# Kernel tuning notes

Measured on AMD Instinct MI355X. Metric: run time of the kernel, lower is better.

Reference implementation:

```python
import jax
import jax.numpy as jnp
from jax import lax

D_MODEL = 1024
BATCH = 2
SEQ = 16384
DEPTH = 2

GRID_W = 64
CTX_LEN = 256
Q_BLOCK = 128
WINDOW = 128
ROPE_BASE = 10000.0
EPS = 1e-6
NEG_INF = -1e30

MLA_HEADS = 8
MLA_NOPE = 64
MLA_ROPE = 32
MLA_V = 64
MLA_Q_RANK = 256
MLA_KV_RANK = 256

GQA_HEADS = 8
GQA_KV_HEADS = 2
GQA_DIM = 64

WIN_HEADS = 8
WIN_KV_HEADS = 2
WIN_DIM = 64

CONV_CH = 512
CONV_K = 3

AB_MIX = MLA_HEADS * MLA_V + GQA_HEADS * GQA_DIM
AB_SPLIT = (MLA_Q_RANK, MLA_KV_RANK, MLA_ROPE,
            GQA_HEADS * GQA_DIM, GQA_KV_HEADS * GQA_DIM, GQA_KV_HEADS * GQA_DIM,
            AB_MIX)
AB_IN = sum(AB_SPLIT)
CD_MIX = WIN_HEADS * WIN_DIM + CONV_CH
CD_SPLIT = (WIN_HEADS * WIN_DIM, WIN_KV_HEADS * WIN_DIM, WIN_KV_HEADS * WIN_DIM,
            CONV_CH, CONV_CH, CONV_CH, CD_MIX)
CD_IN = sum(CD_SPLIT)


def rmsnorm(x, gain=None):
    xf = x.astype(jnp.float32)
    y = xf * lax.rsqrt(jnp.mean(xf * xf, axis=-1, keepdims=True) + EPS)
    if gain is not None:
        y = y * gain.astype(jnp.float32)
    return y.astype(x.dtype)


def adaln(x, mod):
    shift, scale, gate = jnp.split(mod, 3, axis=-1)
    return rmsnorm(x) * (1.0 + scale) + shift, gate


def split_cols(t, sizes):
    out, off = [], 0
    for n in sizes:
        out.append(t[..., off:off + n])
        off += n
    return out


def grid_positions(n):
    rows = n // GRID_W
    row = jnp.repeat(jnp.arange(rows, dtype=jnp.float32), GRID_W)
    col = jnp.tile(jnp.arange(GRID_W, dtype=jnp.float32), rows)
    return row, col


def rope_1d(x, pos):
    half = x.shape[-1] // 2
    inv = ROPE_BASE ** (-jnp.arange(half, dtype=jnp.float32) / half)
    ang = pos[:, None] * inv[None, :]
    cos = jnp.cos(ang)[:, None, :].astype(x.dtype)
    sin = jnp.sin(ang)[:, None, :].astype(x.dtype)
    x1, x2 = x[..., :half], x[..., half:]
    return jnp.concatenate([x1 * cos - x2 * sin, x2 * cos + x1 * sin], axis=-1)


def axial_rope(x, row, col):
    half = x.shape[-1] // 2
    return jnp.concatenate([rope_1d(x[..., :half], row), rope_1d(x[..., half:], col)], axis=-1)


def rope_tail(x, rot_dim, row, col):
    return jnp.concatenate([x[..., :-rot_dim], axial_rope(x[..., -rot_dim:], row, col)], axis=-1)


def ctx_attention(q, k, v, sink=None):
    b, l, h, d = q.shape
    hk = k.shape[2]
    g = h // hk
    qg = q.reshape(b, l, hk, g, d)
    s = jnp.einsum('bqkgd,bnkd->bkgqn', qg, k, preferred_element_type=jnp.float32) * (d ** -0.5)
    if sink is not None:
        sk = jnp.broadcast_to(sink.reshape(hk, g).astype(jnp.float32)[None, :, :, None, None], (b, hk, g, l, 1))
        p = jax.nn.softmax(jnp.concatenate([s, sk], axis=-1), axis=-1)[..., :l]
    else:
        p = jax.nn.softmax(s, axis=-1)
    o = jnp.einsum('bkgqn,bnkd->bqkgd', p.astype(v.dtype), v)
    return o.reshape(b, l, h, v.shape[-1])


def joint_dense_attention(q, k, v, kc, vc):
    b, s, h, d = q.shape
    hk = k.shape[2]
    g = h // hk
    nb = s // Q_BLOCK
    kk = jnp.concatenate([kc, k], axis=1)
    vv = jnp.concatenate([vc, v], axis=1)
    qb = jnp.moveaxis(q.reshape(b, nb, Q_BLOCK, hk, g, d), 1, 0)

    def block(qi):
        sc = jnp.einsum('bqkgd,bnkd->bkgqn', qi, kk, preferred_element_type=jnp.float32) * (d ** -0.5)
        p = jax.nn.softmax(sc, axis=-1)
        return jnp.einsum('bkgqn,bnkd->bqkgd', p.astype(vv.dtype), vv)

    o = lax.map(block, qb)
    return jnp.moveaxis(o, 0, 1).reshape(b, s, h, v.shape[-1])


def joint_window_attention(q, k, v, kc, vc, sink):
    b, s, h, d = q.shape
    hk = k.shape[2]
    g = h // hk
    nb = s // Q_BLOCK
    l = kc.shape[1]
    pad = ((0, 0), (Q_BLOCK, Q_BLOCK), (0, 0), (0, 0))
    kp, vp = jnp.pad(k, pad), jnp.pad(v, pad)

    def bands(t):
        return jnp.concatenate(
            [t[:, j * Q_BLOCK: j * Q_BLOCK + s].reshape(b, nb, Q_BLOCK, hk, t.shape[-1]) for j in range(3)], axis=2)

    kb = jnp.moveaxis(bands(kp), 1, 0)
    vb = jnp.moveaxis(bands(vp), 1, 0)
    qb = jnp.moveaxis(q.reshape(b, nb, Q_BLOCK, hk, g, d), 1, 0)
    blk = jnp.arange(nb)[:, None, None] * Q_BLOCK
    qpos = blk + jnp.arange(Q_BLOCK)[None, :, None]
    kpos = blk - Q_BLOCK + jnp.arange(3 * Q_BLOCK)[None, None, :]
    mask = (jnp.abs(qpos - kpos) <= WINDOW) & (kpos >= 0) & (kpos < s)
    sink_l = sink.reshape(hk, g).astype(jnp.float32)
    scale = d ** -0.5

    def block(args):
        qi, ki, vi, mi = args
        s_loc = jnp.einsum('bqkgd,bmkd->bkgqm', qi, ki, preferred_element_type=jnp.float32) * scale
        s_loc = jnp.where(mi[None, None, None], s_loc, NEG_INF)
        s_ctx = jnp.einsum('bqkgd,blkd->bkgql', qi, kc, preferred_element_type=jnp.float32) * scale
        s_snk = jnp.broadcast_to(sink_l[None, :, :, None, None], (b, hk, g, Q_BLOCK, 1))
        p = jax.nn.softmax(jnp.concatenate([s_ctx, s_loc, s_snk], axis=-1), axis=-1)
        return (jnp.einsum('bkgql,blkd->bqkgd', p[..., :l].astype(vc.dtype), vc)
                + jnp.einsum('bkgqm,bmkd->bqkgd', p[..., l:l + 3 * Q_BLOCK].astype(vi.dtype), vi))

    o = lax.map(block, (qb, kb, vb, mask))
    return jnp.moveaxis(o, 0, 1).reshape(b, s, h, v.shape[-1])


def short_conv(u, w):
    ch = u.shape[-1]
    return lax.conv_general_dilated(u, w[:, None, :].astype(u.dtype), window_strides=(1,),
                                    padding=((CONV_K // 2, CONV_K // 2),),
                                    dimension_numbers=('NWC', 'WIO', 'NWC'), feature_group_count=ch)


def heads_ab(pp, cq_gain, ckv_gain, w_uq, w_ukv, q_gain, k_gain, qg_gain, kg_gain):
    cq, ckv, kr, gq, gk, gv, gate = split_cols(pp, AB_SPLIT)
    lead = pp.shape[:-1]
    qa = (rmsnorm(cq, cq_gain) @ w_uq).reshape(lead + (MLA_HEADS, MLA_NOPE + MLA_ROPE))
    kv = (rmsnorm(ckv, ckv_gain) @ w_ukv).reshape(lead + (MLA_HEADS, MLA_NOPE + MLA_V))
    kr_h = jnp.broadcast_to(kr[..., None, :], lead + (MLA_HEADS, MLA_ROPE))
    ka = jnp.concatenate([kv[..., :MLA_NOPE], kr_h], axis=-1)
    va = kv[..., MLA_NOPE:]
    qb = rmsnorm(gq.reshape(lead + (GQA_HEADS, GQA_DIM)), qg_gain)
    kb = rmsnorm(gk.reshape(lead + (GQA_KV_HEADS, GQA_DIM)), kg_gain)
    vb = gv.reshape(lead + (GQA_KV_HEADS, GQA_DIM))
    return rmsnorm(qa, q_gain), rmsnorm(ka, k_gain), va, qb, kb, vb, gate


def ab_layer(x, xc, mod, mod_c, w_in, w_out, cq_gain, ckv_gain, w_uq, w_ukv, q_gain, k_gain,
             qg_gain, kg_gain, row, col, update_ctx):
    b, s, _ = x.shape
    h, gate = adaln(x, mod)
    hc, gate_c = adaln(xc, mod_c)
    wts = (cq_gain, ckv_gain, w_uq, w_ukv, q_gain, k_gain, qg_gain, kg_gain)
    qa, ka, va, qb, kb, vb, g = heads_ab(h @ w_in, *wts)
    qac, kac, vac, qbc, kbc, vbc, gc = heads_ab(hc @ w_in, *wts)
    qa, ka = rope_tail(qa, MLA_ROPE, row, col), rope_tail(ka, MLA_ROPE, row, col)
    qb, kb = axial_rope(qb, row, col), axial_rope(kb, row, col)
    oa = joint_dense_attention(qa, ka, va, kac, vac).reshape(b, s, -1)
    ob = joint_dense_attention(qb, kb, vb, kbc, vbc).reshape(b, s, -1)
    mix = jnp.concatenate([oa, ob], axis=-1) * jax.nn.silu(g)
    x = x + gate * (mix @ w_out)
    if update_ctx:
        l = xc.shape[1]
        oac = ctx_attention(qac, kac, vac).reshape(b, l, -1)
        obc = ctx_attention(qbc, kbc, vbc).reshape(b, l, -1)
        mixc = jnp.concatenate([oac, obc], axis=-1) * jax.nn.silu(gc)
        xc = xc + gate_c * (mixc @ w_out)
    return x, xc


def heads_cd(pp, q_gain, k_gain):
    pq, pk, pv, gb, gcc, gh, gate = split_cols(pp, CD_SPLIT)
    lead = pp.shape[:-1]
    q = rmsnorm(pq.reshape(lead + (WIN_HEADS, WIN_DIM)), q_gain)
    k = rmsnorm(pk.reshape(lead + (WIN_KV_HEADS, WIN_DIM)), k_gain)
    v = pv.reshape(lead + (WIN_KV_HEADS, WIN_DIM))
    return q, k, v, gb, gcc, gh, gate


def cd_layer(x, xc, mod, mod_c, w_in, w_out, q_gain, k_gain, sink, conv_w, row, col, update_ctx):
    b, s, _ = x.shape
    h, gate = adaln(x, mod)
    hc, gate_c = adaln(xc, mod_c)
    q, k, v, gb, gcv, gh, g = heads_cd(h @ w_in, q_gain, k_gain)
    qc, kc, vc, gbc, gcvc, ghc, gc = heads_cd(hc @ w_in, q_gain, k_gain)
    q, k = axial_rope(q, row, col), axial_rope(k, row, col)
    oc = joint_window_attention(q, k, v, kc, vc, sink).reshape(b, s, -1)
    od = gb * short_conv(gcv * gh, conv_w)
    mix = jnp.concatenate([oc, od], axis=-1) * jax.nn.silu(g)
    x = x + gate * (mix @ w_out)
    if update_ctx:
        l = xc.shape[1]
        occ = ctx_attention(qc, kc, vc, sink).reshape(b, l, -1)
        odc = gbc * short_conv(gcvc * ghc, conv_w)
        mixc = jnp.concatenate([occ, odc], axis=-1) * jax.nn.silu(gc)
        xc = xc + gate_c * (mixc @ w_out)
    return x, xc


def setup_inputs(seed: int = 0) -> dict:
    key = jax.random.key(seed)
    ks = iter(jax.random.split(key, 32))
    f32 = jnp.float32
    n_ab = (DEPTH + 1) // 2
    n_cd = DEPTH // 2

    def nrm(shape, scale):
        return jax.random.normal(next(ks), shape, f32) * scale

    def gain(shape):
        return 1.0 + 0.1 * jax.random.normal(next(ks), shape, f32)

    return {
        'x': nrm((BATCH, SEQ, D_MODEL), 1.0),
        'c': nrm((BATCH, D_MODEL), 1.0),
        'ctx': nrm((BATCH, CTX_LEN, D_MODEL), 1.0),
        'c_ctx': nrm((D_MODEL,), 1.0),
        'mod_w': nrm((DEPTH, D_MODEL, 3 * D_MODEL), D_MODEL ** -0.5),
        'mod_b': nrm((DEPTH, 3 * D_MODEL), 0.02),
        'ab_w_in': nrm((n_ab, D_MODEL, AB_IN), D_MODEL ** -0.5),
        'ab_w_out': nrm((n_ab, AB_MIX, D_MODEL), AB_MIX ** -0.5),
        'mla_cq_gain': gain((n_ab, MLA_Q_RANK)),
        'mla_ckv_gain': gain((n_ab, MLA_KV_RANK)),
        'mla_w_uq': nrm((n_ab, MLA_Q_RANK, MLA_HEADS * (MLA_NOPE + MLA_ROPE)), MLA_Q_RANK ** -0.5),
        'mla_w_ukv': nrm((n_ab, MLA_KV_RANK, MLA_HEADS * (MLA_NOPE + MLA_V)), MLA_KV_RANK ** -0.5),
        'mla_q_gain': gain((n_ab, MLA_NOPE + MLA_ROPE)),
        'mla_k_gain': gain((n_ab, MLA_NOPE + MLA_ROPE)),
        'gqa_q_gain': gain((n_ab, GQA_DIM)),
        'gqa_k_gain': gain((n_ab, GQA_DIM)),
        'cd_w_in': nrm((n_cd, D_MODEL, CD_IN), D_MODEL ** -0.5),
        'cd_w_out': nrm((n_cd, CD_MIX, D_MODEL), CD_MIX ** -0.5),
        'win_q_gain': gain((n_cd, WIN_DIM)),
        'win_k_gain': gain((n_cd, WIN_DIM)),
        'win_sink': nrm((n_cd, WIN_HEADS), 0.5),
        'conv_w': nrm((n_cd, CONV_K, CONV_CH), CONV_K ** -0.5),
    }


def reference(x, c, ctx, c_ctx, mod_w, mod_b, ab_w_in, ab_w_out, mla_cq_gain, mla_ckv_gain,
              mla_w_uq, mla_w_ukv, mla_q_gain, mla_k_gain, gqa_q_gain, gqa_k_gain,
              cd_w_in, cd_w_out, win_q_gain, win_k_gain, win_sink, conv_w):
    n = x.shape[1]
    row, col = grid_positions(n)
    sc = jax.nn.silu(c)
    scc = jax.nn.silu(c_ctx)
    xc = ctx
# ... rest of the reference not shown
```

## Files before the change

### kernel.hip

```cpp
#include <hip/hip_runtime.h>
#include <hip/hip_cooperative_groups.h>
#include <cstdio>
#include <cstdint>
namespace cg = cooperative_groups;

typedef unsigned short u16;
using bf16x8 = __attribute__((ext_vector_type(8))) short;
using s16x4  = __attribute__((ext_vector_type(4))) short;
using f32x16 = __attribute__((ext_vector_type(16))) float;
using u32x4  = __attribute__((ext_vector_type(4))) unsigned;
using u32x2  = __attribute__((ext_vector_type(2))) unsigned;

constexpr int NB = 2, SEQ = 16384, DM = 1024, CL = 256;
constexpr int NLAT = NB * SEQ;
constexpr int NROW = NLAT + NB * CL;
constexpr int KVLEN = CL + SEQ;
constexpr int KV2LEN = KVLEN + 128;
constexpr int LD_AB = 2432, LD_CD = 3328;
constexpr float EPS = 1e-6f;
constexpr float QS_A = 0.14724461f;
constexpr float QS_B = 0.18033688f;
constexpr float LOG2E = 1.4426950408889634f;

constexpr size_t OFF_MODV      = 0;
// ... 375 lines not shown
    for (int k = 0; k < 2; ++k) rope_cs(pos, invM[k], !isctx, cM[k], sM[k]);
    const u16* pp = PP + (size_t)r * LD_AB;
    const u32x2 wq = *(const u32x2*)(pp + lane * 4), wk = *(const u32x2*)(pp + 256 + lane * 4);
    float s1 = bflo(wq[0]) * bflo(wq[0]) + bfhi(wq[0]) * bfhi(wq[0]) + bflo(wq[1]) * bflo(wq[1]) + bfhi(wq[1]) * bfhi(wq[1]);
    float s2 = bflo(wk[0]) * bflo(wk[0]) + bfhi(wk[0]) * bfhi(wk[0]) + bflo(wk[1]) * bflo(wk[1]) + bfhi(wk[1]) * bfhi(wk[1]);
    s1 = wave_sum(s1); s2 = wave_sum(s2);
    const float rstd_cq = rsqrtf(s1 * (1.f / 256) + EPS), rstd_ckv = rsqrtf(s2 * (1.f / 256) + EPS);
    { const u16* qa = QAR + (size_t)r * 768 + h * 96;
      const u32x4 nv = *(const u32x4*)(qa + 8 * t); const unsigned w1 = *(const unsigned*)(qa + 64 + rb), w2 = *(const unsigned*)(qa + 64 + rb + 8);
      float n[8] = {bflo(nv[0]) * rstd_cq, bfhi(nv[0]) * rstd_cq, bflo(nv[1]) * rstd_cq, bfhi(nv[1]) * rstd_cq, bflo(nv[2]) * rstd_cq, bfhi(nv[2]) * rstd_cq, bflo(nv[3]) * rstd_cq, bfhi(nv[3]) * rstd_cq};
      u16* dq = isctx ? QCA + ((size_t)(b * 8 + h) * CL + s) * 96 : QA + ((size_t)(b * 8 + h) * SEQ + s) * 96;
      head96(n, bflo(w1) * rstd_cq, bfhi(w1) * rstd_cq, bflo(w2) * rstd_cq, bfhi(w2) * rstd_cq, dq, t, rb, qgn, qgr, cM, sM, QS_A); }
    { const u16* kv = KVR + (size_t)r * 1024 + h * 128;
      const u32x4 nv = *(const u32x4*)(kv + 8 * t), vv = *(const u32x4*)(kv + 64 + 8 * t);
      const unsigned w1 = *(const unsigned*)(pp + 512 + rb), w2 = *(const unsigned*)(pp + 512 + rb + 8);
      float n[8] = {bflo(nv[0]) * rstd_ckv, bfhi(nv[0]) * rstd_ckv, bflo(nv[1]) * rstd_ckv, bfhi(nv[1]) * rstd_ckv, bflo(nv[2]) * rstd_ckv, bfhi(nv[2]) * rstd_ckv, bflo(nv[3]) * rstd_ckv, bfhi(nv[3]) * rstd_ckv};
      const size_t kr = (size_t)(b * 8 + h) * KVLEN + kpos;
      head96(n, bflo(w1), bfhi(w1), bflo(w2), bfhi(w2), KA + kr * 96, t, rb, kgn, kgr, cM, sM, 1.f);
      const u32x4 vo = {cvtpk(bflo(vv[0]) * rstd_ckv, bfhi(vv[0]) * rstd_ckv), cvtpk(bflo(vv[1]) * rstd_ckv, bfhi(vv[1]) * rstd_ckv),
                        cvtpk(bflo(vv[2]) * rstd_ckv, bfhi(vv[2]) * rstd_ckv), cvtpk(bflo(vv[3]) * rstd_ckv, bfhi(vv[3]) * rstd_ckv)};
      *(u32x4*)(VA + kr * 64 + 8 * t) = vo; }
    { u16* dg = isctx ? QCB + ((size_t)(b * 8 + h) * CL + s) * 64 : QB + ((size_t)(b * 8 + h) * SEQ + s) * 64;
      head64(pp + 544 + h * 64, dg, gb, gqg, cG, sG, QS_B); }
    if (h < 2) {
      const size_t kr = (size_t)(b * 2 + h) * KVLEN + kpos;
      head64(pp + 1056 + h * 64, KB + kr * 64, gb, gkg, cG, sG, 1.f);
      *(u32x4*)(VB + kr * 64 + 8 * t) = *(const u32x4*)(pp + 1184 + h * 64 + 8 * t);
    }
  }
}

__device__ void finalize1(const Params& p) {
  const int tid = opaque_tid(), lane = tid & 63, gw = blockIdx.x * 8 + (tid >> 6), nw = gridDim.x * 8;
  const int h = lane >> 3, t = lane & 7;
  char* ws = p.ws;
  const u16* PP = (const u16*)(ws + OFF_PP);
  u16* Q2 = (u16*)(ws + OFF_Q2); u16* K2 = (u16*)(ws + OFF_K2); u16* V2 = (u16*)(ws + OFF_V2);
  u16* MIX = (u16*)(ws + OFF_H);
  const int gb = t < 4 ? 4 * t : 32 + 4 * (t - 4);
  float qg[8], kg[8], invG[4];
#pragma unroll
  for (int e = 0; e < 8; ++e) { const int d = gb + (e & 3) + (e >> 2) * 16; qg[e] = p.win_q_gain[d]; kg[e] = p.win_k_gain[d]; }
#pragma unroll
  for (int e = 0; e < 4; ++e) invG[e] = exp2f(-(float)(4 * (t & 3) + e) * (13.287712379549449f / 16.f));
  float cw[3][8];
#pragma unroll
  for (int j = 0; j < 3; ++j)
#pragma unroll
    for (int e = 0; e < 8; ++e) cw[j][e] = p.conv_w[j * 512 + lane * 8 + e];
  for (int r = gw; r < NROW + 512; r += nw) {
    if (r >= NROW) {
      int slab = (r - NROW) >> 7, pr = (r - NROW) & 127;
      size_t kr = (size_t)slab * KV2LEN + KVLEN + pr;
      K2[kr * 64 + lane] = 0; V2[kr * 64 + lane] = 0;
      continue;
    }
    const bool isctx = r >= NLAT;
    int b, s, kpos; float pos = 0.f;
    if (!isctx) { b = r >> 14; s = r & 16383; kpos = CL + s; pos = t < 4 ? (float)(s >> 6) : (float)(s & 63); }
    else { int rc = r - NLAT; b = rc >> 8; s = rc & 255; kpos = s; }
    float cG[4], sG[4];
#pragma unroll
    for (int e = 0; e < 4; ++e) rope_cs(pos, invG[e], !isctx, cG[e], sG[e]);
    const u16* pp = PP + (size_t)r * LD_CD;
    if (!isctx) head64(pp + h * 64, Q2 + ((size_t)(b * 8 + h) * SEQ + s) * 64, gb, qg, cG, sG, QS_B);
    if (h < 2) {
      const size_t kr = (size_t)(b * 2 + h) * KV2LEN + kpos;
      head64(pp + 512 + h * 64, K2 + kr * 64, gb, kg, cG, sG, 1.f);
      *(u32x4*)(V2 + kr * 64 + 8 * t) = *(const u32x4*)(pp + 640 + h * 64 + 8 * t);
    }
    if (!isctx) {
      const int c0 = lane * 8;
      float y[8];
#pragma unroll
      for (int e = 0; e < 8; ++e) y[e] = 0.f;
#pragma unroll
      for (int j = 0; j < 3; ++j) {
        const int sj = s + j - 1;
        if (sj >= 0 && sj < SEQ) {
          const u16* pj = pp + (ptrdiff_t)(j - 1) * LD_CD;
          u32x4 a = *(const u32x4*)(pj + 1280 + c0), bb = *(const u32x4*)(pj + 1792 + c0);
#pragma unroll
          for (int e = 0; e < 4; ++e) {
            y[2 * e]     += bflo(a[e]) * bflo(bb[e]) * cw[j][2 * e];
            y[2 * e + 1] += bfhi(a[e]) * bfhi(bb[e]) * cw[j][2 * e + 1];
          }
        }
      }
      u32x4 gbv = *(const u32x4*)(pp + 768 + c0), gt = *(const u32x4*)(pp + 2304 + 512 + c0);
      u32x4 o;
#pragma unroll
      for (int e = 0; e < 4; ++e) {
        float v0 = bflo(gbv[e]) * y[2 * e] * silu_f(bflo(gt[e]));
        float v1 = bfhi(gbv[e]) * y[2 * e + 1] * silu_f(bfhi(gt[e]));
        o[e] = cvtpk(v0, v1);
      }
      *(u32x4*)(MIX + (size_t)r * 1024 + 512 + c0) = o;
    }
  }
}

#define KSWZ(row, colB) ((row) * 272 + (colB))
__device__ __forceinline__ int v_st2(int k, int c) { const int kk = k; return ((kk >> 3) * 2 + (c >> 5)) * 512 + ((kk & 7) * 32 + (c & 31)) * 2; }
__device__ __forceinline__ int v_rd_base(int lane) { return ((lane & 3) << 3) | (((lane >> 2) & 3) << 6) | (((lane >> 4) & 1) << 5) | (((lane >> 5) & 1) << 8); }
constexpr int v_rd_off2(int d0, int ks, int half) { return d0 * 512 + ks * 2048 + half * 1024; }
template <int OFF> __device__ __forceinline__ s16x4 tr_read(int vb) {
  s16x4 r; asm volatile("ds_read_b64_tr_b16 %0, %1 offset:%2" : "=&v"(r) : "v"(vb), "i"(OFF) : "memory"); return r;
}
template <int D0> __device__ __forceinline__ void pv_one(f32x16& od, int vb, bf16x8 pa0, bf16x8 pa1, bf16x8 pa2, bf16x8 pa3) {
  const s16x4 l0 = tr_read<v_rd_off2(D0, 0, 0)>(vb), h0 = tr_read<v_rd_off2(D0, 0, 1)>(vb), l1 = tr_read<v_rd_off2(D0, 1, 0)>(vb), h1 = tr_read<v_rd_off2(D0, 1, 1)>(vb);
  const s16x4 l2 = tr_read<v_rd_off2(D0, 2, 0)>(vb), h2 = tr_read<v_rd_off2(D0, 2, 1)>(vb), l3 = tr_read<v_rd_off2(D0, 3, 0)>(vb), h3 = tr_read<v_rd_off2(D0, 3, 1)>(vb);
  asm volatile("s_waitcnt lgkmcnt(0)" ::: "memory"); SBAR();
#define PK(L, H) (bf16x8){L[0], L[1], L[2], L[3], H[0], H[1], H[2], H[3]}
  od = __builtin_amdgcn_mfma_f32_32x32x16_bf16(pa0, PK(l0, h0), od, 0, 0, 0);
  od = __builtin_amdgcn_mfma_f32_32x32x16_bf16(pa1, PK(l1, h1), od, 0, 0, 0);
  od = __builtin_amdgcn_mfma_f32_32x32x16_bf16(pa2, PK(l2, h2), od, 0, 0, 0);
  od = __builtin_amdgcn_mfma_f32_32x32x16_bf16(pa3, PK(l3, h3), od, 0, 0, 0);
#undef PK
}
__device__ __forceinline__ void pv_all(f32x16* o, int vb, bf16x8 pa0, bf16x8 pa1, bf16x8 pa2, bf16x8 pa3) {
  pv_one<0>(o[0], vb, pa0, pa1, pa2, pa3); pv_one<1>(o[1], vb, pa0, pa1, pa2, pa3);
}
__device__ __forceinline__ void pv_exp(f32x16* o, int vb, bf16x8 pa0, bf16x8 pa1, bf16x8 pa2, bf16x8 pa3, f32x16& n0, f32x16& n1) {
#define PK(L, H) (bf16x8){L[0], L[1], L[2], L[3], H[0], H[1], H[2], H[3]}
  { const s16x4 l0 = tr_read<v_rd_off2(0, 0, 0)>(vb), h0 = tr_read<v_rd_off2(0, 0, 1)>(vb), l1 = tr_read<v_rd_off2(0, 1, 0)>(vb), h1 = tr_read<v_rd_off2(0, 1, 1)>(vb);
    const s16x4 l2 = tr_read<v_rd_off2(0, 2, 0)>(vb), h2 = tr_read<v_rd_off2(0, 2, 1)>(vb), l3 = tr_read<v_rd_off2(0, 3, 0)>(vb), h3 = tr_read<v_rd_off2(0, 3, 1)>(vb);
#pragma unroll
    for (int r = 0; r < 8; ++r) n0[r] = __builtin_amdgcn_exp2f(n0[r]);
    asm volatile("s_waitcnt lgkmcnt(0)" ::: "memory"); SBAR();
    o[0] = __builtin_amdgcn_mfma_f32_32x32x16_bf16(pa0, PK(l0, h0), o[0], 0, 0, 0);
    o[0] = __builtin_amdgcn_mfma_f32_32x32x16_bf16(pa1, PK(l1, h1), o[0], 0, 0, 0);
    o[0] = __builtin_amdgcn_mfma_f32_32x32x16_bf16(pa2, PK(l2, h2), o[0], 0, 0, 0);
    o[0] = __builtin_amdgcn_mfma_f32_32x32x16_bf16(pa3, PK(l3, h3), o[0], 0, 0, 0); }
  { const s16x4 l0 = tr_read<v_rd_off2(1, 0, 0)>(vb), h0 = tr_read<v_rd_off2(1, 0, 1)>(vb), l1 = tr_read<v_rd_off2(1, 1, 0)>(vb), h1 = tr_read<v_rd_off2(1, 1, 1)>(vb);
    const s16x4 l2 = tr_read<v_rd_off2(1, 2, 0)>(vb), h2 = tr_read<v_rd_off2(1, 2, 1)>(vb), l3 = tr_read<v_rd_off2(1, 3, 0)>(vb), h3 = tr_read<v_rd_off2(1, 3, 1)>(vb);
#pragma unroll
    for (int r = 8; r < 16; ++r) n0[r] = __builtin_amdgcn_exp2f(n0[r]);
    asm volatile("s_waitcnt lgkmcnt(0)" ::: "memory"); SBAR();
    o[1] = __builtin_amdgcn_mfma_f32_32x32x16_bf16(pa0, PK(l0, h0), o[1], 0, 0, 0);
    o[1] = __builtin_amdgcn_mfma_f32_32x32x16_bf16(pa1, PK(l1, h1), o[1], 0, 0, 0);
    o[1] = __builtin_amdgcn_mfma_f32_32x32x16_bf16(pa2, PK(l2, h2), o[1], 0, 0, 0);
    o[1] = __builtin_amdgcn_mfma_f32_32x32x16_bf16(pa3, PK(l3, h3), o[1], 0, 0, 0); }
#undef PK
#pragma unroll
  for (int r = 0; r < 16; ++r) n1[r] = __builtin_amdgcn_exp2f(n1[r]);
}

__device__ __forceinline__ void expall(f32x16& p0, f32x16& p1) {
#pragma unroll
  for (int r = 0; r < 16; ++r) p0[r] = __builtin_amdgcn_exp2f(p0[r]);
#pragma unroll
  for (int r = 0; r < 16; ++r) p1[r] = __builtin_amdgcn_exp2f(p1[r]);
}
__device__ __forceinline__ void finishSM(f32x16& p0, f32x16& p1, float& lsum, bf16x8& pa0, bf16x8& pa1, bf16x8& pa2, bf16x8& pa3) {
  float ps = 0;
#pragma unroll
  for (int r = 0; r < 16; ++r) ps += p0[r];
#pragma unroll
  for (int r = 0; r < 16; ++r) ps += p1[r];
  lsum += ps;
#define PK4(P, BASE, OUT) do { u32x4 w = {cvtpk(P[BASE + 0], P[BASE + 1]), cvtpk(P[BASE + 2], P[BASE + 3]), cvtpk(P[BASE + 4], P[BASE + 5]), cvtpk(P[BASE + 6], P[BASE + 7])}; \
    OUT = *reinterpret_cast<bf16x8*>(&w); } while (0)
  PK4(p0, 0, pa0); PK4(p0, 8, pa1); PK4(p1, 0, pa2); PK4(p1, 8, pa3);
#undef PK4
}
template <int NQK>
__device__ __forceinline__ void qkt(f32x16& p0, f32x16& p1, const char* Ks, const bf16x8* qr, int r32, int hi, const float shift) {
  p0 = f32x16{}; p1 = f32x16{};
#pragma unroll
  for (int d0 = 0; d0 < NQK; ++d0) { int cb = (d0 * 16 + hi * 8) * 2;
    bf16x8 b0 = *reinterpret_cast<const bf16x8*>(Ks + KSWZ(r32, cb));
    bf16x8 b1 = *reinterpret_cast<const bf16x8*>(Ks + KSWZ(32 + r32, cb));
    p0 = __builtin_amdgcn_mfma_f32_32x32x16_bf16(b0, qr[d0], p0, 0, 0, 0);
    p1 = __builtin_amdgcn_mfma_f32_32x32x16_bf16(b1, qr[d0], p1, 0, 0, 0); }
  if (__builtin_expect(shift != 0.f, 0)) {
#pragma unroll
    for (int r = 0; r < 16; ++r) { p0[r] -= shift; p1[r] -= shift; }
  }
}

#define PK4X(P, BASE, OUT) do { u32x4 w_ = {cvtpk(P[BASE + 0], P[BASE + 1]), cvtpk(P[BASE + 2], P[BASE + 3]), cvtpk(P[BASE + 4], P[BASE + 5]), cvtpk(P[BASE + 6], P[BASE + 7])}; \
    OUT = *reinterpret_cast<bf16x8*>(&w_); } while (0)
template <int NQK>
__device__ __forceinline__ void qkt_fin(f32x16& n0, f32x16& n1, const char* Ks, const bf16x8* qr, int r32, int hi, const float shift,
                                        f32x16& o0, f32x16& o1, float& lsum, bf16x8& pa0, bf16x8& pa1, bf16x8& pa2, bf16x8& pa3) {
  n0 = f32x16{}; n1 = f32x16{};
  float ps = 0.f;
  bf16x8 kc0 = *reinterpret_cast<const bf16x8*>(Ks + KSWZ(r32, (hi * 8) * 2));
  bf16x8 kc1 = *reinterpret_cast<const bf16x8*>(Ks + KSWZ(32 + r32, (hi * 8) * 2));
#pragma unroll
  for (int d0 = 0; d0 < NQK; ++d0) {
    bf16x8 kn0 = kc0, kn1 = kc1;
    if (d0 + 1 < NQK) { const int cb = ((d0 + 1) * 16 + hi * 8) * 2;
      kn0 = *reinterpret_cast<const bf16x8*>(Ks + KSWZ(r32, cb)); kn1 = *reinterpret_cast<const bf16x8*>(Ks + KSWZ(32 + r32, cb)); }
    n0 = __builtin_amdgcn_mfma_f32_32x32x16_bf16(kc0, qr[d0], n0, 0, 0, 0);
    n1 = __builtin_amdgcn_mfma_f32_32x32x16_bf16(kc1, qr[d0], n1, 0, 0, 0);
#define PIN(X) asm volatile("" : "+v"(X))
    if (NQK == 6) {
      if (d0 == 0) { PK4X(o0, 0, pa0); }
      if (d0 == 1) { PIN(o0); PK4X(o0, 8, pa1); }
      if (d0 == 2) { _Pragma("unroll") for (int r = 0; r < 16; ++r) ps += o0[r]; }
      if (d0 == 3) { PIN(o1); PK4X(o1, 0, pa2); _Pragma("unroll") for (int r = 0; r < 8; ++r) ps += o1[r]; }
      if (d0 == 4) { PIN(o1); PK4X(o1, 8, pa3); _Pragma("unroll") for (int r = 8; r < 16; ++r) ps += o1[r]; }
    } else {
      if (d0 == 0) { PK4X(o0, 0, pa0); PK4X(o0, 8, pa1); }
      if (d0 == 1) { _Pragma("unroll") for (int r = 0; r < 16; ++r) ps += o0[r]; }
      if (d0 == 2) { PIN(o1); PK4X(o1, 0, pa2); _Pragma("unroll") for (int r = 0; r < 8; ++r) ps += o1[r]; }
      if (d0 == 3) { PIN(o1); PK4X(o1, 8, pa3); _Pragma("unroll") for (int r = 8; r < 16; ++r) ps += o1[r]; }
    }
#undef PIN
    asm volatile("" : "+v"(ps), "+v"(pa0), "+v"(pa1), "+v"(pa2), "+v"(pa3));
    kc0 = kn0; kc1 = kn1;
    SBAR();
  }
  lsum += ps;
  if (__builtin_expect(shift != 0.f, 0)) {
#pragma unroll
    for (int r = 0; r < 16; ++r) { n0[r] -= shift; n1[r] -= shift; }
  }
}

template <int NQK, int MODE, int LDG>
__device__ __forceinline__ void attn_body(const u16* __restrict__ Qb, const u16* __restrict__ Kh, const u16* __restrict__ Vh,
                                          const int NT, const int q0, const float sink2, const float mbound,
                                          u16* __restrict__ mix0, const u16* __restrict__ gate0, char* lds) {
  constexpr int DK = NQK * 16;
  constexpr int SHM_V = 8192, SHM_K = 17408;
  int tid_ = threadIdx.x; asm volatile("" : "+v"(tid_));
  const int tid = tid_, wid = __builtin_amdgcn_readfirstlane(tid >> 6), lane = tid & 63, r32 = lane & 31, hi = lane >> 5;
  char* V_lds = lds; char* K_lds = lds + 5 * SHM_V;
  float* wsf = (float*)(lds + 5 * SHM_V + 5 * SHM_K) + wid * 64; float* li_l = wsf;
  float lsum = 0; f32x16 o[2] = {}; bf16x8 qr[NQK];
  const float shift = mbound > 80.f ? mbound - 80.f : 0.f;
  const u16* Qw = Qb + (size_t)(wid * 32 + r32) * DK + hi * 8;
#pragma unroll
  for (int d0 = 0; d0 < NQK; ++d0) qr[d0] = *(const bf16x8*)(Qw + d0 * 16);
  const int srow = tid >> 3, sc8 = tid & 7;
  const int kst0 = KSWZ(srow, sc8 * 16), kst1 = KSWZ(srow, 128 + sc8 * 16), vst = v_st2(srow, sc8 * 8);
  const int vb0 = (int)(uintptr_t)V_lds + v_rd_base(lane);
  const bool k1on = (NQK == 6) && (sc8 < 4);
  const unsigned koff0 = srow * DK + sc8 * 8, voff0 = srow * 64 + sc8 * 8;
  struct { bf16x8 k0, k1, v0; } st[2];
#define TROW(j) (MODE == 0 ? (j) * 64 : ((j) < 4 ? (j) * 64 : q0 + 128 + ((j) - 4) * 64))
#define SLOAD(i, kr) do { const u16* kp_ = Kh + (unsigned)((kr) * DK); st[i].k0 = *(const bf16x8*)(kp_ + koff0);   \
    if (k1on) st[i].k1 = *(const bf16x8*)(kp_ + koff0 + 64);                                                           \
    const u16* vp_ = Vh + (unsigned)((kr) * 64); st[i].v0 = *(const bf16x8*)(vp_ + voff0); } while (0)
#define SWRITE(b, i) do { *(bf16x8*)(K_lds + (b) * SHM_K + kst0) = st[i].k0; if (k1on) *(bf16x8*)(K_lds + (b) * SHM_K + kst1) = st[i].k1; \
    *(bf16x8*)(V_lds + (b) * SHM_V + vst) = st[i].v0; } while (0)
#define MASKT(P0, P1, j) do { if (MODE == 1 && (j) >= 4) { const int kb_ = q0 - 128 + ((j) - 4) * 64, qp_ = q0 + wid * 32 + r32;    \
    _Pragma("unroll") for (int r = 0; r < 16; ++r) { int k0_ = kb_ + crow(r, hi), k1_ = k0_ + 32; int d0_ = qp_ - k0_, d1_ = qp_ - k1_; \
      bool ok0 = (d0_ <= 128) && (d0_ >= -128) && (k0_ >= 0) && (k0_ < SEQ); bool ok1 = (d1_ <= 128) && (d1_ >= -128) && (k1_ >= 0) && (k1_ < SEQ); \
      P0[r] = ok0 ? P0[r] : -1e30f; P1[r] = ok1 ? P1[r] : -1e30f; } } } while (0)
  f32x16 pA0, pA1, pB0, pB1; bf16x8 pa0, pa1, pa2, pa3;
#define NXS(x) ((x) + 1 == 5 ? 0 : (x) + 1)
  __syncthreads();
  SLOAD(0, TROW(0)); asm volatile("s_waitcnt vmcnt(0)" ::: "memory"); SWRITE(0, 0);
  SLOAD(0, TROW(1)); SWRITE(1, 0);
  SLOAD(0, TROW(2)); SWRITE(2, 0);
  if (3 < NT) SLOAD(0, TROW(3));
  if (4 < NT) SLOAD(1, TROW(4));
  __syncthreads();
  qkt<NQK>(pA0, pA1, K_lds, qr, r32, hi, shift); MASKT(pA0, pA1, 0); expall(pA0, pA1);
  int c = 0;
  for (int j = 1; j + 1 < NT; j += 2) {
    const int sj = NXS(c), sj1 = NXS(sj), sj2 = NXS(sj1), sj3 = NXS(sj2);
    SBAR(); SWRITE(sj2, 0); if (j + 3 < NT) SWRITE(sj3, 1); SBAR();
    qkt_fin<NQK>(pB0, pB1, K_lds + sj * SHM_K, qr, r32, hi, shift, pA0, pA1, lsum, pa0, pa1, pa2, pa3); MASKT(pB0, pB1, j); SBAR();
    if (j + 4 < NT) SLOAD(0, TROW(j + 4)); SBAR();
    pv_exp(o, vb0 + c * SHM_V, pa0, pa1, pa2, pa3, pB0, pB1);
    SBAR();
    qkt_fin<NQK>(pA0, pA1, K_lds + sj1 * SHM_K, qr, r32, hi, shift, pB0, pB1, lsum, pa0, pa1, pa2, pa3); MASKT(pA0, pA1, j + 1); SBAR();
    if (j + 5 < NT) SLOAD(1, TROW(j + 5)); SBAR();
    pv_exp(o, vb0 + sj * SHM_V, pa0, pa1, pa2, pa3, pA0, pA1);
    __syncthreads();
    c = sj1;
  }
  { const int sl = NXS(c);
    SBAR(); qkt_fin<NQK>(pB0, pB1, K_lds + sl * SHM_K, qr, r32, hi, shift, pA0, pA1, lsum, pa0, pa1, pa2, pa3); MASKT(pB0, pB1, NT - 1); SBAR();
    pv_all(o, vb0 + c * SHM_V, pa0, pa1, pa2, pa3); expall(pB0, pB1);
    finishSM(pB0, pB1, lsum, pa0, pa1, pa2, pa3); SBAR();
    pv_all(o, vb0 + sl * SHM_V, pa0, pa1, pa2, pa3); }
#undef NXS
  float l_reg;
  { auto rr = __builtin_amdgcn_permlane32_swap(__float_as_uint(lsum), __float_as_uint(lsum), false, false);
    l_reg = __uint_as_float(rr[0]) + __uint_as_float(rr[1]); }
  if (MODE == 1) l_reg += __builtin_amdgcn_exp2f(sink2 - shift);
  if (hi == 0) li_l[r32] = l_reg; asm volatile("s_waitcnt lgkmcnt(0)" ::: "memory");
  float rli[16];
#pragma unroll
  for (int r = 0; r < 16; ++r) rli[r] = __builtin_amdgcn_rcpf(li_l[crow(r, hi)]);
#pragma unroll
  for (int r = 0; r < 16; ++r) { const int orow = wid * 32 + crow(r, hi);
#pragma unroll
    for (int d0 = 0; d0 < 2; ++d0) {
      const float g = bf2f(gate0[(size_t)orow * LDG + d0 * 32 + r32]);
      mix0[(size_t)orow * 1024 + d0 * 32 + r32] = f2bf(o[d0][r] * rli[r] * silu_f(g));
    } }
#undef TROW
#undef SLOAD
#undef SWRITE
#undef MASKT
}

template <int NQK, int LDG>
__device__ __forceinline__ void attn_body2(const u16* __restrict__ Qb, const u16* __restrict__ Kh, const u16* __restrict__ Vh,
                                           const int NT, const float mbound, u16* __restrict__ mix0, const u16* __restrict__ gate0, char* lds) {
  constexpr int DK = NQK * 16;
  constexpr int SHM_V = 8192, SHM_K = 17408;
  int tid_ = threadIdx.x; asm volatile("" : "+v"(tid_));
  const int tid = tid_, wid = __builtin_amdgcn_readfirstlane(tid >> 6), lane = tid & 63, r32 = lane & 31, hi = lane >> 5;
  char* V_lds = lds; char* K_lds = lds + 5 * SHM_V;
  float* wsf = (float*)(lds + 5 * SHM_V + 5 * SHM_K) + wid * 64;
  float lsA = 0, lsB = 0; f32x16 oA[2] = {}, oB[2] = {}; bf16x8 qA[NQK], qB[NQK];
  const float shift = mbound > 80.f ? mbound - 80.f : 0.f;
  const u16* Qw = Qb + (size_t)(wid * 64 + r32) * DK + hi * 8;
#pragma unroll
  for (int d0 = 0; d0 < NQK; ++d0) { qA[d0] = *(const bf16x8*)(Qw + d0 * 16); qB[d0] = *(const bf16x8*)(Qw + 32 * DK + d0 * 16); }
  const int srow = tid >> 3, sc8 = tid & 7;
  const int kst0 = KSWZ(srow, sc8 * 16), kst1 = KSWZ(srow, 128 + sc8 * 16), vst = v_st2(srow, sc8 * 8);
  const int vb0 = (int)(uintptr_t)V_lds + v_rd_base(lane);
  const bool k1on = (NQK == 6) && (sc8 < 4);
  const unsigned koff0 = srow * DK + sc8 * 8, voff0 = srow * 64 + sc8 * 8;
  struct { bf16x8 k0, k1, v0; } st[2];
#define SLOAD(i, kr) do { const u16* kp_ = Kh + (unsigned)((kr) * DK); st[i].k0 = *(const bf16x8*)(kp_ + koff0);   \
    if (k1on) st[i].k1 = *(const bf16x8*)(kp_ + koff0 + 64);                                                           \
    const u16* vp_ = Vh + (unsigned)((kr) * 64); st[i].v0 = *(const bf16x8*)(vp_ + voff0); } while (0)
#define SWRITE(b, i) do { *(bf16x8*)(K_lds + (b) * SHM_K + kst0) = st[i].k0; if (k1on) *(bf16x8*)(K_lds + (b) * SHM_K + kst1) = st[i].k1; \
    *(bf16x8*)(V_lds + (b) * SHM_V + vst) = st[i].v0; } while (0)
#define NXS(x) ((x) + 1 == 5 ? 0 : (x) + 1)
#define UNIT(PN0, PN1, QN, KS, PO0, PO1, LSO, OO, VS) do {                                                                      \
    qkt_fin<NQK>(PN0, PN1, K_lds + (KS) * SHM_K, QN, r32, hi, shift, PO0, PO1, LSO, pa0, pa1, pa2, pa3); SBAR();               \
    pv_exp(OO, vb0 + (VS) * SHM_V, pa0, pa1, pa2, pa3, PN0, PN1); SBAR(); } while (0)
  f32x16 pA0, pA1, pB0, pB1; bf16x8 pa0, pa1, pa2, pa3;
  __syncthreads();
  SLOAD(0, 0); asm volatile("s_waitcnt vmcnt(0)" ::: "memory"); SWRITE(0, 0);
  SLOAD(0, 64); SWRITE(1, 0);
  SLOAD(0, 128); SWRITE(2, 0);
  if (3 < NT) SLOAD(0, 3 * 64);
  if (4 < NT) SLOAD(1, 4 * 64);
  __syncthreads();
  qkt<NQK>(pA0, pA1, K_lds, qA, r32, hi, shift); expall(pA0, pA1);
  int c = 0;
  for (int i = 0; 2 * i + 2 < NT; ++i) {
    const int s1 = NXS(c), s2 = NXS(s1), s3 = NXS(s2), s4 = NXS(s3);
    SBAR(); if (2 * i + 3 < NT) SWRITE(s3, 0); if (2 * i + 4 < NT) SWRITE(s4, 1); SBAR();
    UNIT(pB0, pB1, qB, c, pA0, pA1, lsA, oA, c);
    if (2 * i + 5 < NT) SLOAD(0, (2 * i + 5) * 64); SBAR();
    UNIT(pA0, pA1, qA, s1, pB0, pB1, lsB, oB, c);
    if (2 * i + 6 < NT) SLOAD(1, (2 * i + 6) * 64); SBAR();
    UNIT(pB0, pB1, qB, s1, pA0, pA1, lsA, oA, s1);
    UNIT(pA0, pA1, qA, s2, pB0, pB1, lsB, oB, s1);
    __syncthreads();
    c = s2;
  }
  { const int s1 = NXS(c);
    UNIT(pB0, pB1, qB, c, pA0, pA1, lsA, oA, c);
    UNIT(pA0, pA1, qA, s1, pB0, pB1, lsB, oB, c);
    UNIT(pB0, pB1, qB, s1, pA0, pA1, lsA, oA, s1);
    finishSM(pB0, pB1, lsB, pa0, pa1, pa2, pa3); SBAR();
    pv_all(oB, vb0 + s1 * SHM_V, pa0, pa1, pa2, pa3); }
#undef UNIT
#undef NXS
#undef SLOAD
#undef SWRITE
  float lA, lB;
  { auto rr = __builtin_amdgcn_permlane32_swap(__float_as_uint(lsA), __float_as_uint(lsA), false, false); lA = __uint_as_float(rr[0]) + __uint_as_float(rr[1]); }
  { auto rr = __builtin_amdgcn_permlane32_swap(__float_as_uint(lsB), __float_as_uint(lsB), false, false); lB = __uint_as_float(rr[0]) + __uint_as_float(rr[1]); }
  if (hi == 0) { wsf[r32] = lA; wsf[32 + r32] = lB; }
  asm volatile("s_waitcnt lgkmcnt(0)" ::: "memory");
#pragma unroll
  for (int g = 0; g < 2; ++g) {
    float rli[16];
#pragma unroll
    for (int r = 0; r < 16; ++r) rli[r] = __builtin_amdgcn_rcpf(wsf[g * 32 + crow(r, hi)]);
#pragma unroll
    for (int r = 0; r < 16; ++r) { const int orow = wid * 64 + g * 32 + crow(r, hi);
#pragma unroll
      for (int d0 = 0; d0 < 2; ++d0) {
        const float gt = bf2f(gate0[(size_t)orow * LDG + d0 * 32 + r32]);
        const float ov = g == 0 ? oA[d0][r] : oB[d0][r];
        mix0[(size_t)orow * 1024 + d0 * 32 + r32] = f2bf(ov * rli[r] * silu_f(gt));
      } }
  }
}

__global__ void __launch_bounds__(512, 1) mega(Params p) {
  extern __shared__ __attribute__((aligned(16))) char lds[];
  cg::grid_group grid = cg::this_grid();
  const int bid = blockIdx.x, nblk = gridDim.x;
  char* ws = p.ws;
  float* modv = (float*)(ws + OFF_MODV);
  u16* H = (u16*)(ws + OFF_H);
  u16* PP = (u16*)(ws + OFF_PP);
  float* XC1 = (float*)(ws + OFF_XC1);
  unsigned* gcnt = (unsigned*)(ws + OFF_END);
  if (bid == 0 && threadIdx.x == 0) __hip_atomic_store(gcnt, 0u, __ATOMIC_RELAXED, __HIP_MEMORY_SCOPE_AGENT);

  if (p.ph_lo <= 0 && 0 < p.ph_hi) {
  for (int u = bid; u < 192; u += nblk) mod_unit(p, u, lds);
  }
  if (p.ph_lo <= 0 && 0 + 1 < p.ph_hi) grid.sync();
  if (p.ph_lo <= 1 && 1 < p.ph_hi) {
  for (int u = bid; u < 2064; u += nblk) transpose_unit(p, u, lds);
  adaln_phase(p.x, nullptr, p.ctx, modv, H);
  }
  if (p.ph_lo <= 1 && 1 + 1 < p.ph_hi) gbar(gcnt, 1u * gridDim.x);
  if (p.ph_lo <= 2 && 2 < p.ph_hi) {
  { TileIter ti(130, 19); GPre g; int nt = 0, mt = 0; const u16* Wt = (const u16*)(ws + OFF_WT_IN_AB);
    if (ti.valid()) { ti.get(mt, nt); gemm_preload(H, 1024, Wt, 1024, mt * 256, nt * 128, g); }
    while (ti.valid()) {
      f32x16 acc[2][2]; const int m0 = mt * 256, n0 = nt * 128;
      gemm_tile<0>(H, 1024, Wt, 1024, 1024, m0, n0, acc, lds, g);
      ti.next(); if (ti.valid()) { ti.get(mt, nt); gemm_preload(H, 1024, Wt, 1024, mt * 256, nt * 128, g); }
      epi_bf16(acc, PP, LD_AB, m0, n0, lds);
    } }
  }
  if (p.ph_lo <= 2 && 2 + 1 < p.ph_hi) gbar(gcnt, 2u * gridDim.x);
  if (p.ph_lo <= 3 && 3 < p.ph_hi) {
  { TileIter ti(130, 14); GPre g; int nt = 0, mt = 0;
    const u16* Wq = (const u16*)(ws + OFF_WT_UQ); const u16* Wkv = (const u16*)(ws + OFF_WT_UKV);
    if (ti.valid()) { ti.get(mt, nt); gemm_preload(nt < 6 ? PP : PP + 256, LD_AB, nt < 6 ? Wq : Wkv, 256, mt * 256, (nt < 6 ? nt : nt - 6) * 128, g); }
    while (ti.valid()) {
      f32x16 acc[2][2]; const int m0 = mt * 256, cn = nt, n0 = (nt < 6 ? nt : nt - 6) * 128;
      gemm_tile<0>(cn < 6 ? PP : PP + 256, LD_AB, cn < 6 ? Wq : Wkv, 256, 256, m0, n0, acc, lds, g);
      ti.next(); if (ti.valid()) { ti.get(mt, nt); gemm_preload(nt < 6 ? PP : PP + 256, LD_AB, nt < 6 ? Wq : Wkv, 256, mt * 256, (nt < 6 ? nt : nt - 6) * 128, g); }
      if (cn < 6) epi_bf16(acc, H, 768, m0, n0, lds); else epi_bf16(acc, (u16*)p.out, 1024, m0, n0, lds);
    } }
  }
  if (p.ph_lo <= 3 && 3 + 1 < p.ph_hi) gbar(gcnt, 3u * gridDim.x);
  if (p.ph_lo <= 4 && 4 < p.ph_hi) {
  finalize0(p);
  }
  if (p.ph_lo <= 4 && 4 + 1 < p.ph_hi) gbar(gcnt, 4u * gridDim.x);
  if (p.ph_lo <= 5 && 5 < p.ph_hi) {
  const float mbA = LOG2E * 9.7979590f * 1.02f * vmaxabs(p.q_gain, 96) * vmaxabs(p.k_gain, 96);
  const float mbB = LOG2E * 8.f * 1.02f * vmaxabs(p.gq_gain, 64) * vmaxabs(p.gk_gain, 64);
  for (int it = bid; it < 1568; it += nblk) {
    if (it < 1024) {
      const int round = it >> 8, blk = it & 255, xcd = blk & 7, cl = blk >> 3;
      const int pair = xcd * 2 + (round >> 1), b = pair >> 3, h = pair & 7, qoff = ((round & 1) * 32 + cl) * 256;
      const size_t r0 = (size_t)b * SEQ + qoff;
      attn_body<6, 0, LD_AB>((const u16*)(ws + OFF_QA) + ((size_t)(b * 8 + h) * SEQ + qoff) * 96,
                             (const u16*)(ws + OFF_KA) + (size_t)(b * 8 + h) * KVLEN * 96, (const u16*)(ws + OFF_VA) + (size_t)(b * 8 + h) * KVLEN * 64,
                             KVLEN / 64, 0, 0.f, mbA, H + r0 * 1024 + h * 64, PP + r0 * LD_AB + 1312 + h * 64, lds);
    } else if (it < 1536) {
      const int i2 = it - 1024, g = i2 >> 8, blk = i2 & 255, xcd = blk & 7, cl = blk >> 3;
      const int pi = xcd >> 1, b = pi >> 1, kvh = pi & 1, idx = (xcd & 1) * 64 + g * 32 + cl;
      const int h = kvh * 4 + (idx >> 5), qoff = (idx & 31) * 512;
      const size_t r0 = (size_t)b * SEQ + qoff;
      attn_body2<4, LD_AB>((const u16*)(ws + OFF_QB) + ((size_t)(b * 8 + h) * SEQ + qoff) * 64,
                           (const u16*)(ws + OFF_KB) + (size_t)(b * 2 + kvh) * KVLEN * 64, (const u16*)(ws + OFF_VB) + (size_t)(b * 2 + kvh) * KVLEN * 64,
                           KVLEN / 64, mbB, H + r0 * 1024 + 512 + h * 64, PP + r0 * LD_AB + 1312 + 512 + h * 64, lds);
    } else {
      const int ci = it - 1536, b = (ci >> 3) & 1, h = ci & 7; const bool mla = ci < 16; const int kvh = mla ? h : (h >> 2);
      const size_t r0 = (size_t)NLAT + b * CL, qrow = (size_t)(b * 8 + h) * CL;
      if (mla) attn_body<6, 0, LD_AB>((const u16*)(ws + OFF_QCA) + qrow * 96, (const u16*)(ws + OFF_KA) + (size_t)(b * 8 + kvh) * KVLEN * 96,
                                      (const u16*)(ws + OFF_VA) + (size_t)(b * 8 + kvh) * KVLEN * 64, CL / 64, 0, 0.f, mbA, H + r0 * 1024 + h * 64, PP + r0 * LD_AB + 1312 + h * 64, lds);
      else attn_body<4, 0, LD_AB>((const u16*)(ws + OFF_QCB) + qrow * 64, (const u16*)(ws + OFF_KB) + (size_t)(b * 2 + kvh) * KVLEN * 64,
                                  (const u16*)(ws + OFF_VB) + (size_t)(b * 2 + kvh) * KVLEN * 64, CL / 64, 0, 0.f, mbB, H + r0 * 1024 + 512 + h * 64, PP + r0 * LD_AB + 1312 + 512 + h * 64, lds);
    }
  }
  }
  if (p.ph_lo <= 5 && 5 + 1 < p.ph_hi) gbar(gcnt, 5u * gridDim.x);
  if (p.ph_lo <= 6 && 6 < p.ph_hi) {
  { TileIter ti(130, 8); GPre g; int nt = 0, mt = 0; const u16* Wt = (const u16*)(ws + OFF_WT_OUT_AB);
    if (ti.valid()) { ti.get(mt, nt); gemm_preload(H, 1024, Wt, 1024, mt * 256, nt * 128, g); }
    while (ti.valid()) {
      f32x16 acc[2][2]; const int m0 = mt * 256, n0 = nt * 128; const bool lat = m0 < NLAT;
      const int tid_ = opaque_tid(), wid_ = tid_ >> 6, lane_ = tid_ & 63;
      const size_t eoff = (size_t)((lat ? m0 : m0 - NLAT) + (wid_ & 3) * 64 + (lane_ >> 4)) * 1024 + n0 + (wid_ >> 2) * 64 + 4 * (lane_ & 15);
      ResPre rp;
      gemm_tile<1>(H, 1024, Wt, 1024, 1024, m0, n0, acc, lds, g, (lat ? p.x : p.ctx) + eoff, &rp);
      ti.next(); if (ti.valid()) { ti.get(mt, nt); gemm_preload(H, 1024, Wt, 1024, mt * 256, nt * 128, g); }
      if (lat) epi_res<false, true>(acc, rp, (u16*)(ws + OFF_X1B) + eoff, modv + (m0 >> 14) * 3072 + 2048, n0, lds);
      else epi_res<false, false>(acc, rp, XC1 + eoff, modv + 2 * 3072 + 2048, n0, lds);
    } }
  }
  if (p.ph_lo <= 6 && 6 + 1 < p.ph_hi) gbar(gcnt, 6u * gridDim.x);
  if (p.ph_lo <= 7 && 7 < p.ph_hi) {
  adaln_phase(nullptr, (const u16*)(ws + OFF_X1B), XC1, modv + 3 * 3072, H);
  }
  if (p.ph_lo <= 7 && 7 + 1 < p.ph_hi) gbar(gcnt, 7u * gridDim.x);
  if (p.ph_lo <= 8 && 8 < p.ph_hi) {
  { TileIter ti(130, 26); GPre g; int nt = 0, mt = 0; const u16* Wt = (const u16*)(ws + OFF_WT_IN_CD);
    if (ti.valid()) { ti.get(mt, nt); gemm_preload(H, 1024, Wt, 1024, mt * 256, nt * 128, g); }
    while (ti.valid()) {
      f32x16 acc[2][2]; const int m0 = mt * 256, n0 = nt * 128;
      gemm_tile<0>(H, 1024, Wt, 1024, 1024, m0, n0, acc, lds, g);
      ti.next(); if (ti.valid()) { ti.get(mt, nt); gemm_preload(H, 1024, Wt, 1024, mt * 256, nt * 128, g); }
      epi_bf16(acc, PP, LD_CD, m0, n0, lds);
    } }
  }
  if (p.ph_lo <= 8 && 8 + 1 < p.ph_hi) gbar(gcnt, 8u * gridDim.x);
  if (p.ph_lo <= 9 && 9 < p.ph_hi) {
  finalize1(p);
  }
  if (p.ph_lo <= 9 && 9 + 1 < p.ph_hi) gbar(gcnt, 9u * gridDim.x);
  if (p.ph_lo <= 10 && 10 < p.ph_hi) {
  const float mbW = LOG2E * 8.f * 1.02f * vmaxabs(p.win_q_gain, 64) * vmaxabs(p.win_k_gain, 64);
  for (int it = bid; it < 1024; it += nblk) {
    const int g = it >> 8, blk = it & 255, xcd = blk & 7, cl = blk >> 3;
    const int pi = xcd >> 1, b = pi >> 1, kvh = pi & 1, idx = (xcd & 1) * 128 + g * 32 + cl;
    const int h = kvh * 4 + (idx >> 6), qblk = idx & 63;
    const size_t r0 = (size_t)b * SEQ + qblk * 256;
    attn_body<4, 1, LD_CD>((const u16*)(ws + OFF_Q2) + ((size_t)(b * 8 + h) * SEQ + qblk * 256) * 64,
                    (const u16*)(ws + OFF_K2) + (size_t)(b * 2 + kvh) * KV2LEN * 64, (const u16*)(ws + OFF_V2) + (size_t)(b * 2 + kvh) * KV2LEN * 64,
                    12, qblk * 256, p.win_sink[h] * LOG2E, mbW, H + r0 * 1024 + h * 64, PP + r0 * LD_CD + 2304 + h * 64, lds);
  }
  }
  if (p.ph_lo <= 10 && 10 + 1 < p.ph_hi) gbar(gcnt, 10u * gridDim.x);
  if (p.ph_lo <= 11 && 11 < p.ph_hi) {
  { TileIter ti(128, 8); GPre g; int nt = 0, mt = 0; const u16* Wt = (const u16*)(ws + OFF_WT_OUT_CD);
    if (ti.valid()) { ti.get(mt, nt); gemm_preload(H, 1024, Wt, 1024, mt * 256, nt * 128, g); }
    while (ti.valid()) {
      f32x16 acc[2][2]; const int m0 = mt * 256, n0 = nt * 128;
      const int tid_ = opaque_tid(), wid_ = tid_ >> 6, lane_ = tid_ & 63;
      const size_t eoff = (size_t)(m0 + (wid_ & 3) * 64 + (lane_ >> 4)) * 1024 + n0 + (wid_ >> 2) * 64 + 4 * (lane_ & 15);
      ResPre rp;
      gemm_tile<2>(H, 1024, Wt, 1024, 1024, m0, n0, acc, lds, g, (const u16*)(ws + OFF_X1B) + eoff, &rp);
      ti.next(); if (ti.valid()) { ti.get(mt, nt); gemm_preload(H, 1024, Wt, 1024, mt * 256, nt * 128, g); }
      epi_res<true, false>(acc, rp, p.out + eoff, modv + 3 * 3072 + (m0 >> 14) * 3072 + 2048, n0, lds);
    } }
  }
}

extern "C" void kernel_launch(void* const* d_in, const int* in_sizes, int n_in, void* d_out, int out_size, void* d_ws, size_t ws_size, hipStream_t stream) {
  static int grid_blocks = 0;
  if (!grid_blocks) {
    if (n_in != 22 || out_size != NLAT * DM || ws_size < OFF_END + 4096) {
      fprintf(stderr, "kernel_launch: shape/ws mismatch n_in %d out %d ws %zu need %zu\n", n_in, out_size, ws_size, (size_t)OFF_END);
      return;
    }
    if (hipFuncSetAttribute((const void*)mega, hipFuncAttributeMaxDynamicSharedMemorySize, LDS_BYTES) != hipSuccess) {
      fprintf(stderr, "kernel_launch: hipFuncSetAttribute failed\n"); return;
    }
    int dev = 0, cus = 0, per_cu = 0;
    (void)hipGetDevice(&dev);
    (void)hipDeviceGetAttribute(&cus, hipDeviceAttributeMultiprocessorCount, dev);
    (void)hipOccupancyMaxActiveBlocksPerMultiprocessor(&per_cu, mega, 512, LDS_BYTES);
    if (per_cu < 1) { fprintf(stderr, "kernel_launch: occupancy 0\n"); return; }
    grid_blocks = cus;
  }
  Params p{};
  p.x = (const float*)d_in[0]; p.c = (const float*)d_in[1]; p.ctx = (const float*)d_in[2]; p.c_ctx = (const float*)d_in[3];
  p.mod_w = (const float*)d_in[4]; p.mod_b = (const float*)d_in[5]; p.ab_w_in = (const float*)d_in[6]; p.ab_w_out = (const float*)d_in[7];
  p.cq_gain = (const float*)d_in[8]; p.ckv_gain = (const float*)d_in[9]; p.w_uq = (const float*)d_in[10]; p.w_ukv = (const float*)d_in[11];
  p.q_gain = (const float*)d_in[12]; p.k_gain = (const float*)d_in[13]; p.gq_gain = (const float*)d_in[14]; p.gk_gain = (const float*)d_in[15];
  p.cd_w_in = (const float*)d_in[16]; p.cd_w_out = (const float*)d_in[17]; p.win_q_gain = (const float*)d_in[18]; p.win_k_gain = (const float*)d_in[19];
  p.win_sink = (const float*)d_in[20]; p.conv_w = (const float*)d_in[21];
  p.out = (float*)d_out; p.ws = (char*)d_ws;
#if MULTI_LAUNCH
  for (int ph = 0; ph < 12; ++ph) {
    p.ph_lo = ph; p.ph_hi = ph + 1;
    hipLaunchKernelGGL(mega, dim3(grid_blocks), dim3(512), LDS_BYTES, stream, p);
  }
#else
  p.ph_lo = 0; p.ph_hi = 12;
  void* args[] = {&p};
  hipError_t e = hipLaunchCooperativeKernel((void*)mega, dim3(grid_blocks), dim3(512), args, LDS_BYTES, stream);
  if (e != hipSuccess) fprintf(stderr, "cooperative launch failed: %s (grid %d)\n", hipGetErrorString(e), grid_blocks);
#endif
}
```

Measured before the change: 4.170 ms.

## Run MLA latent attention with 512-row query tiles via attn_body2 three-stage ring

The MLA latent attention items now use the two-query-group attn_body2 path (512 query rows per work item, 1024 per block pair) instead of attn_body with 256-row tiles. This halves the MLA work items and the number of times each K/V tile is streamed through LDS. A new non-R5 variant of attn_body2 uses a 3-slot LDS ring with one register stage, since the 96-wide MLA keys need more LDS per slot. The cost is fewer, longer work items, which may leave CUs less evenly loaded, and a shallower prefetch pipeline.

```diff
diff --git a/kernel.hip b/kernel.hip
--- a/kernel.hip
+++ b/kernel.hip
@@ -701,7 +701,7 @@
 #undef MASKT
 }
 
-template <int NQK, int LDG>
+template <int NQK, int LDG, bool R5>
 __device__ __forceinline__ void attn_body2(const u16* __restrict__ Qb, const u16* __restrict__ Kh, const u16* __restrict__ Vh,
                                            const int NT, const float mbound, u16* __restrict__ mix0, const u16* __restrict__ gate0, char* lds) {
   constexpr int DK = NQK * 16;
@@ -720,7 +720,7 @@
   const int vb0 = (int)(uintptr_t)V_lds + v_rd_base(lane);
   const bool k1on = (NQK == 6) && (sc8 < 4);
   const unsigned koff0 = srow * DK + sc8 * 8, voff0 = srow * 64 + sc8 * 8;
-  struct { bf16x8 k0, k1, v0; } st[2];
+  struct { bf16x8 k0, k1, v0; } st[R5 ? 2 : 1];
 #define SLOAD(i, kr) do { const u16* kp_ = Kh + (unsigned)((kr) * DK); st[i].k0 = *(const bf16x8*)(kp_ + koff0);   \
     if (k1on) st[i].k1 = *(const bf16x8*)(kp_ + koff0 + 64);                                                           \
     const u16* vp_ = Vh + (unsigned)((kr) * 64); st[i].v0 = *(const bf16x8*)(vp_ + voff0); } while (0)
@@ -731,6 +731,7 @@
     qkt_fin<NQK>(PN0, PN1, K_lds + (KS) * SHM_K, QN, r32, hi, shift, PO0, PO1, LSO, pa0, pa1, pa2, pa3); SBAR();               \
     pv_exp(OO, vb0 + (VS) * SHM_V, pa0, pa1, pa2, pa3, PN0, PN1); SBAR(); } while (0)
   f32x16 pA0, pA1, pB0, pB1; bf16x8 pa0, pa1, pa2, pa3;
+  if constexpr (R5) {
   __syncthreads();
   SLOAD(0, 0); asm volatile("s_waitcnt vmcnt(0)" ::: "memory"); SWRITE(0, 0);
   SLOAD(0, 64); SWRITE(1, 0);
@@ -758,6 +759,29 @@
     UNIT(pB0, pB1, qB, s1, pA0, pA1, lsA, oA, s1);
     finishSM(pB0, pB1, lsB, pa0, pa1, pa2, pa3); SBAR();
     pv_all(oB, vb0 + s1 * SHM_V, pa0, pa1, pa2, pa3); }
+  } else {
+#define NX3(x) ((x) + 1 == 3 ? 0 : (x) + 1)
+    __syncthreads();
+    SLOAD(0, 0); asm volatile("s_waitcnt vmcnt(0)" ::: "memory"); SWRITE(0, 0);
+    SLOAD(0, 64); SWRITE(1, 0);
+    if (2 < NT) SLOAD(0, 128);
+    __syncthreads();
+    qkt<NQK>(pA0, pA1, K_lds, qA, r32, hi, shift); expall(pA0, pA1);
+    int c = 0;
+    for (int t = 0; t + 1 < NT; ++t) {
+      const int s1 = NX3(c), s2 = NX3(s1);
+      SBAR(); if (t + 2 < NT) SWRITE(s2, 0); SBAR();
+      UNIT(pB0, pB1, qB, c, pA0, pA1, lsA, oA, c);
+      if (t + 3 < NT) SLOAD(0, (t + 3) * 64); SBAR();
+      UNIT(pA0, pA1, qA, s1, pB0, pB1, lsB, oB, c);
+      __syncthreads();
+      c = s1;
+    }
+    UNIT(pB0, pB1, qB, c, pA0, pA1, lsA, oA, c);
+    finishSM(pB0, pB1, lsB, pa0, pa1, pa2, pa3); SBAR();
+    pv_all(oB, vb0 + c * SHM_V, pa0, pa1, pa2, pa3);
+#undef NX3
+  }
 #undef UNIT
 #undef NXS
 #undef SLOAD
@@ -834,24 +858,24 @@
   if (p.ph_lo <= 5 && 5 < p.ph_hi) {
   const float mbA = LOG2E * 9.7979590f * 1.02f * vmaxabs(p.q_gain, 96) * vmaxabs(p.k_gain, 96);
   const float mbB = LOG2E * 8.f * 1.02f * vmaxabs(p.gq_gain, 64) * vmaxabs(p.gk_gain, 64);
-  for (int it = bid; it < 1568; it += nblk) {
-    if (it < 1024) {
+  for (int it = bid; it < 1056; it += nblk) {
+    if (it < 512) {
       const int round = it >> 8, blk = it & 255, xcd = blk & 7, cl = blk >> 3;
-      const int pair = xcd * 2 + (round >> 1), b = pair >> 3, h = pair & 7, qoff = ((round & 1) * 32 + cl) * 256;
+      const int pair = xcd * 2 + round, b = pair >> 3, h = pair & 7, qoff = cl * 512;
       const size_t r0 = (size_t)b * SEQ + qoff;
-      attn_body<6, 0, LD_AB>((const u16*)(ws + OFF_QA) + ((size_t)(b * 8 + h) * SEQ + qoff) * 96,
-                             (const u16*)(ws + OFF_KA) + (size_t)(b * 8 + h) * KVLEN * 96, (const u16*)(ws + OFF_VA) + (size_t)(b * 8 + h) * KVLEN * 64,
-                             KVLEN / 64, 0, 0.f, mbA, H + r0 * 1024 + h * 64, PP + r0 * LD_AB + 1312 + h * 64, lds);
-    } else if (it < 1536) {
-      const int i2 = it - 1024, g = i2 >> 8, blk = i2 & 255, xcd = blk & 7, cl = blk >> 3;
+      attn_body2<6, LD_AB, false>((const u16*)(ws + OFF_QA) + ((size_t)(b * 8 + h) * SEQ + qoff) * 96,
+                                  (const u16*)(ws + OFF_KA) + (size_t)(b * 8 + h) * KVLEN * 96, (const u16*)(ws + OFF_VA) + (size_t)(b * 8 + h) * KVLEN * 64,
+                                  KVLEN / 64, mbA, H + r0 * 1024 + h * 64, PP + r0 * LD_AB + 1312 + h * 64, lds);
+    } else if (it < 1024) {
+      const int i2 = it - 512, g = i2 >> 8, blk = i2 & 255, xcd = blk & 7, cl = blk >> 3;
       const int pi = xcd >> 1, b = pi >> 1, kvh = pi & 1, idx = (xcd & 1) * 64 + g * 32 + cl;
       const int h = kvh * 4 + (idx >> 5), qoff = (idx & 31) * 512;
       const size_t r0 = (size_t)b * SEQ + qoff;
-      attn_body2<4, LD_AB>((const u16*)(ws + OFF_QB) + ((size_t)(b * 8 + h) * SEQ + qoff) * 64,
+      attn_body2<4, LD_AB, true>((const u16*)(ws + OFF_QB) + ((size_t)(b * 8 + h) * SEQ + qoff) * 64,
                            (const u16*)(ws + OFF_KB) + (size_t)(b * 2 + kvh) * KVLEN * 64, (const u16*)(ws + OFF_VB) + (size_t)(b * 2 + kvh) * KVLEN * 64,
                            KVLEN / 64, mbB, H + r0 * 1024 + 512 + h * 64, PP + r0 * LD_AB + 1312 + 512 + h * 64, lds);
     } else {
-      const int ci = it - 1536, b = (ci >> 3) & 1, h = ci & 7; const bool mla = ci < 16; const int kvh = mla ? h : (h >> 2);
+      const int ci = it - 1024, b = (ci >> 3) & 1, h = ci & 7; const bool mla = ci < 16; const int kvh = mla ? h : (h >> 2);
       const size_t r0 = (size_t)NLAT + b * CL, qrow = (size_t)(b * 8 + h) * CL;
       if (mla) attn_body<6, 0, LD_AB>((const u16*)(ws + OFF_QCA) + qrow * 96, (const u16*)(ws + OFF_KA) + (size_t)(b * 8 + kvh) * KVLEN * 96,
                                       (const u16*)(ws + OFF_VA) + (size_t)(b * 8 + kvh) * KVLEN * 64, CL / 64, 0, 0.f, mbA, H + r0 * 1024 + h * 64, PP + r0 * LD_AB + 1312 + h * 64, lds);
```

Result: faster. 4.086 ms (-2.0%).
